# Optimization experiments

Measured on AMD Instinct MI355X. Metric: run time of the kernel, lower is better.

Reference implementation:

```python
"""Hybrid autoregressive decoder trunk of DEPTH layers.
Each layer: RMSNorm -> one combined input projection whose columns are split between
  (a) Mamba-2 SSD head group (z gate, x/B/C with depthwise causal conv, dt; chunked SSD scan; gated RMSNorm)
  (b) multi-scale causal pooling head group (4 channel groups, trailing means over 2/4/8/16 positions minus the token,
      per-group linear map, per-channel scale)
-> concatenation over head groups -> one output projection -> residual add;
RMSNorm -> gated MLP with a width-3 causal depthwise conv between up-projection and activation -> residual add;
per-layer input embedding p[i] projected to D_MODEL, times a sigmoid gate from the normalised residual -> residual add.
Final RMSNorm.
Inputs: x (BATCH, SEQ, D_MODEL), p (DEPTH, BATCH, SEQ, D_PLE), per-layer parameters stacked on a leading DEPTH axis.
Output: (BATCH, SEQ, D_MODEL).
"""
import math
import jax, jax.numpy as jnp
from jax import lax

D_MODEL = 1024
BATCH = 2
SEQ = 16384
DEPTH = 4

D_PLE = 256
SSD_WIDTH = 512
SSD_HEAD_DIM = 64
SSD_HEADS = SSD_WIDTH // SSD_HEAD_DIM
SSD_GROUPS = 2
SSD_STATE = 128
SSD_CONV = 4
SSD_CHUNK = 128
SSD_XBC = SSD_WIDTH + 2 * SSD_GROUPS * SSD_STATE
POOL_WINDOWS = (2, 4, 8, 16)
POOL_WIDTH = D_MODEL - SSD_WIDTH
POOL_GROUP = POOL_WIDTH // len(POOL_WINDOWS)
D_MIX = SSD_WIDTH + POOL_WIDTH
D_IN_PROJ = SSD_WIDTH + SSD_XBC + SSD_HEADS + POOL_WIDTH
D_FF = 2816
FFN_CONV = 3
EPS = 1e-6


def rmsnorm(x, g):
    xf = x.astype(jnp.float32)
    y = xf * lax.rsqrt(jnp.mean(xf * xf, axis=-1, keepdims=True) + EPS)
    return (y * g.astype(jnp.float32)).astype(x.dtype)


def causal_dwconv(x, w, b):
    k_taps = w.shape[0]
    s = x.shape[1]
    xp = jnp.pad(x, ((0, 0), (k_taps - 1, 0), (0, 0)))
    out = b + xp[:, 0:s] * w[0]
    for k in range(1, k_taps):
        out = out + xp[:, k:k + s] * w[k]
    return out


def segsum_exp(a):
    q = a.shape[-1]
    cs = jnp.cumsum(a, axis=-1)
    diff = cs[..., :, None] - cs[..., None, :]
    mask = jnp.tril(jnp.ones((q, q), dtype=bool))
    return jnp.exp(jnp.where(mask, diff, -jnp.inf))


def ssd_scan(x, dt, A, B, C):
    b, l, h, p = x.shape
    g, n = B.shape[-2:]
    e = h // g
    q = SSD_CHUNK
    c = l // q
    X = (x * dt[..., None]).reshape(b, c, q, g, e, p)
    a = (dt * A).reshape(b, c, q, g, e).transpose(0, 3, 4, 1, 2)
    Bc = B.reshape(b, c, q, g, n)
    Cc = C.reshape(b, c, q, g, n)
    a_cs = jnp.cumsum(a, axis=-1)
    CB = jnp.einsum('bclgn,bcsgn->bgcls', Cc, Bc)
    M = CB[:, :, None] * segsum_exp(a)
    y_diag = jnp.einsum('bgecls,bcsgep->bclgep', M, X)
    decay_states = jnp.exp(a_cs[..., -1:] - a_cs).transpose(0, 3, 4, 1, 2)
    states = jnp.einsum('bclgn,bclgep->bcgepn', Bc, X * decay_states[..., None])
    chunk_decay = jnp.exp(a_cs[..., -1])

    def step(s, inp):
        dec, st = inp
        return s * dec[..., None, None] + st, s

    init = jnp.zeros((b, g, e, p, n), jnp.float32)
    _, prev = lax.scan(step, init, (jnp.moveaxis(chunk_decay, -1, 0), jnp.moveaxis(states, 1, 0)))
    y_off = jnp.einsum('bclgn,cbgepn->bclgep', Cc, prev) * jnp.exp(a_cs).transpose(0, 3, 4, 1, 2)[..., None]
    return (y_diag + y_off).reshape(b, l, h, p)


def ssd_branch(z, xbc, dt_raw, conv_w, conv_b, dt_bias, a_log, d_skip, norm_g):
    b, s, _ = z.shape
    f32 = jnp.float32
    xbc = jax.nn.silu(causal_dwconv(xbc, conv_w, conv_b))
    xs, Bm, Cm = jnp.split(xbc, [SSD_WIDTH, SSD_WIDTH + SSD_GROUPS * SSD_STATE], axis=-1)
    dt = jax.nn.softplus(dt_raw.astype(f32) + dt_bias.astype(f32))
    A = -jnp.exp(a_log.astype(f32))
    xh = xs.astype(f32).reshape(b, s, SSD_HEADS, SSD_HEAD_DIM)
    y = ssd_scan(xh, dt, A,
                 Bm.astype(f32).reshape(b, s, SSD_GROUPS, SSD_STATE),
                 Cm.astype(f32).reshape(b, s, SSD_GROUPS, SSD_STATE))
    y = y + xh * d_skip.astype(f32)[:, None]
    y = y.reshape(b, s, SSD_WIDTH) * jax.nn.silu(z.astype(f32))
    gs = SSD_WIDTH // SSD_GROUPS
    y = rmsnorm(y.reshape(b, s, SSD_GROUPS, gs), norm_g.reshape(SSD_GROUPS, gs))
    return y.reshape(b, s, SSD_WIDTH).astype(z.dtype)


def pool_branch(u, pool_w, pool_scale):
    b, s, _ = u.shape
    f32 = jnp.float32
    uf = u.astype(f32).reshape(b, s, len(POOL_WINDOWS), POOL_GROUP)
    cs = jnp.cumsum(uf, axis=1)
    pos = jnp.arange(1, s + 1, dtype=f32)
    outs = []
    for gi, w in enumerate(POOL_WINDOWS):
        c = cs[:, :, gi]
        lag = jnp.pad(c, ((0, 0), (w, 0), (0, 0)))[:, :s]
        mean = (c - lag) / jnp.minimum(pos, float(w))[:, None]
        outs.append(mean - uf[:, :, gi])
    pooled = jnp.stack(outs, axis=2)
    mixed = jnp.einsum('bsgc,gcd->bsgd', pooled, pool_w.astype(f32))
    return (mixed.reshape(b, s, POOL_WIDTH) * pool_scale.astype(f32)).astype(u.dtype)


def conv_ffn(h, w_up, conv_w, conv_b, w_down):
    up = causal_dwconv(h @ w_up, conv_w, conv_b)
    gate, val = jnp.split(up, 2, axis=-1)
    return (jax.nn.gelu(gate) * val) @ w_down


def setup_inputs(seed: int = 0) -> dict:
    key = jax.random.key(seed)
    ks = jax.random.split(key, 24)
    f32 = jnp.float32
    L = DEPTH

    def nrm(k, shape, scale):
        return jax.random.normal(k, shape, f32) * scale

    def gain(k, shape):
        return 1.0 + 0.02 * jax.random.normal(k, shape, f32)

    dt0 = jnp.exp(jax.random.uniform(ks[5], (L, SSD_HEADS), f32, math.log(1e-3), math.log(1e-1)))
    return {
        'x': jax.random.normal(ks[0], (BATCH, SEQ, D_MODEL), f32),
        'p': jax.random.normal(ks[1], (DEPTH, BATCH, SEQ, D_PLE), f32),
        'mix_norm_g': gain(ks[2], (L, D_MODEL)),
        'w_in': nrm(ks[3], (L, D_MODEL, D_IN_PROJ), D_MODEL ** -0.5),
        'ssd_conv_w': nrm(ks[4], (L, SSD_CONV, SSD_XBC), SSD_CONV ** -0.5),
        'ssd_conv_b': nrm(ks[6], (L, SSD_XBC), 0.02),
        'ssd_dt_bias': dt0 + jnp.log(-jnp.expm1(-dt0)),
        'ssd_a_log': jnp.log(jax.random.uniform(ks[7], (L, SSD_HEADS), f32, 1.0, 16.0)),
        'ssd_d': gain(ks[8], (L, SSD_HEADS)),
        'ssd_norm_g': gain(ks[9], (L, SSD_WIDTH)),
        'pool_w': nrm(ks[10], (L, len(POOL_WINDOWS), POOL_GROUP, POOL_GROUP), POOL_GROUP ** -0.5),
        'pool_scale': gain(ks[11], (L, POOL_WIDTH)),
        'w_out': nrm(ks[12], (L, D_MIX, D_MODEL), D_MIX ** -0.5),
        'ffn_norm_g': gain(ks[13], (L, D_MODEL)),
        'ffn_w_up': nrm(ks[14], (L, D_MODEL, 2 * D_FF), D_MODEL ** -0.5),
        'ffn_conv_w': nrm(ks[15], (L, FFN_CONV, 2 * D_FF), FFN_CONV ** -0.5),
        'ffn_conv_b': nrm(ks[16], (L, 2 * D_FF), 0.02),
        'ffn_w_down': nrm(ks[17], (L, D_FF, D_MODEL), D_FF ** -0.5),
        'ple_norm_g': gain(ks[18], (L, D_MODEL)),
        'ple_w_gate': nrm(ks[19], (L, D_MODEL, D_MODEL), D_MODEL ** -0.5),
        'ple_w_proj': nrm(ks[20], (L, D_PLE, D_MODEL), D_PLE ** -0.5),
        'final_norm_g': gain(ks[21], (D_MODEL,)),
    }


def reference(x, p, mix_norm_g, w_in, ssd_conv_w, ssd_conv_b, ssd_dt_bias, ssd_a_log, ssd_d, ssd_norm_g,
              pool_w, pool_scale, w_out, ffn_norm_g, ffn_w_up, ffn_conv_w, ffn_conv_b, ffn_w_down,
              ple_norm_g, ple_w_gate, ple_w_proj, final_norm_g):
    h = x
    splits = [SSD_WIDTH, SSD_WIDTH + SSD_XBC, SSD_WIDTH + SSD_XBC + SSD_HEADS]
    for i in range(DEPTH):
        proj = rmsnorm(h, mix_norm_g[i]) @ w_in[i]
        z, xbc, dt_raw, u = jnp.split(proj, splits, axis=-1)
        y_ssd = ssd_branch(z, xbc, dt_raw, ssd_conv_w[i], ssd_conv_b[i], ssd_dt_bias[i],
                           ssd_a_log[i], ssd_d[i], ssd_norm_g[i])
        y_pool = pool_branch(u, pool_w[i], pool_scale[i])
        h = h + jnp.concatenate([y_ssd, y_pool], axis=-1) @ w_out[i]
        h = h + conv_ffn(rmsnorm(h, ffn_norm_g[i]), ffn_w_up[i], ffn_conv_w[i], ffn_conv_b[i], ffn_w_down[i])
        h = h + (p[i] @ ple_w_proj[i]) * jax.nn.sigmoid(rmsnorm(h, ple_norm_g[i]) @ ple_w_gate[i])
    return rmsnorm(h, final_norm_g)
```

## Files before the change

### kernel.hip

```cpp
#include <hip/hip_runtime.h>
#include <hip/hip_cooperative_groups.h>
#include <cstdio>
#include <cstdint>
namespace cg = cooperative_groups;
namespace pg8 {
#define PG8_LAS __attribute__((address_space(3)))
typedef unsigned short bf16_t;
typedef short bf16x8 __attribute__((ext_vector_type(8)));
typedef float f32x4 __attribute__((ext_vector_type(4)));
typedef unsigned u32x4 __attribute__((ext_vector_type(4)));
constexpr int BM = 256, BK = 64, HALF = 128, HTB = HALF * BK * 2  , STAGE_BYTES = 8 * HTB, NXCD = 8, WGM = 8;

__host__ __device__ __forceinline__ int lds_byte(int r, int c) { const int st = (r >> 4) * 2 + (c >> 5), rr = r & 15, cc = c & 31, ob = rr * 64 + cc * 2; return st * 1024 + (ob ^ (((ob >> 9) & 1) << 5)); }
__host__ __device__ __forceinline__ void stage_rc(int b, int& R, int& C) { const int st = b / 1024, sb = b % 1024, swz = sb ^ (((sb >> 9) & 1) << 5); R = (st >> 1) * 16 + swz / 64; C = (st & 1) * 32 + (swz % 64) / 2; }
__host__ __device__ __forceinline__ int perm32(int rho) { const int n = rho >> 4, i = rho & 15; return 8 * (i >> 2) + 4 * n + (i & 3); }

struct Unit { int pm, pn; };
struct Gemm { const bf16_t* A; const bf16_t* Bt; int M, N, K; };

struct StaticOrder {
    int nM, nN, nwg, G, c;
    __host__ __device__ void init(int M, int N, int G_, int c_) { nM = M / BM; nN = N / BM; nwg = nM * nN; G = G_; c = c_; }
    __host__ __device__ bool next(int i, Unit& u) const {
        const long L = (long)i * G + c; if (L >= nwg) return false;
// ... 268 lines not shown
                        u32x4 w; w.x = cvt_pk_bf16(v[0], v[1]); w.y = cvt_pk_bf16(v[2], v[3]); w.z = cvt_pk_bf16(v[4], v[5]); w.w = cvt_pk_bf16(v[6], v[7]);
                        *(u32x4*)(hb + off) = w;
                        const float r0 = bf_lo(w.x), r1v = bf_hi(w.x), r2 = bf_lo(w.y), r3 = bf_hi(w.y), r4 = bf_lo(w.z), r5 = bf_hi(w.z), r6 = bf_lo(w.w), r7 = bf_hi(w.w);
                        sq += ((r0 * r0 + r1v * r1v) + (r2 * r2 + r3 * r3)) + ((r4 * r4 + r5 * r5) + (r6 * r6 + r7 * r7)); }
                    sq += __shfl_xor(sq, 16); sq += __shfl_xor(sq, 32);
                    if (fq == 0) ssw[(size_t)row * 16 + u.pn * 4 + wc] = sq; } }
    }
};
template <bool UP> struct RsOrder : pg8::StaticOrder {
    const float* ss; LAS float* rsbuf; const float* cw; const float* cb; LAS float* pbuf; mutable int na;
    __device__ __forceinline__ void a_ready(const pg8::Unit& u) const {
        int t = threadIdx.x; asm volatile("" : "+v"(t));
        const int par = na & 1; ++na;
        if (UP) { const int qd = t >> 6, c = 2 * (t & 63);
            const float* src = ((qd & 3) == 3 ? cb : cw + (size_t)(qd & 3) * DUP) + (qd >> 2) * DFF + u.pn * 128 + c;
            const f32x2 v = *(const f32x2*)src;
            *(LAS f32x2*)(pbuf + par * 1024 + qd * 128 + c) = v; }
        if (t < 256) { rsbuf[par * 256 + t] = row_rstd(ss, u.pm * 256 + t); }
    }
};
__device__ __forceinline__ f32x2 gelu_tanh2(f32x2 v) {
    const f32x2 t = v * (v * v * 0.044715f + 1.0f), a = t * (-2.302208198f);
    f32x2 e; e.x = __builtin_amdgcn_exp2f(a.x); e.y = __builtin_amdgcn_exp2f(a.y);
    const f32x2 d = e + 1.0f; f32x2 r; r.x = __builtin_amdgcn_rcpf(d.x); r.y = __builtin_amdgcn_rcpf(d.y);
    return v * r;
}
struct EpiUp {
    static constexpr bool PERM = true, AFTER_DRAIN = false;
    bf16_t* act; const LAS float* rsbuf; const LAS float* pbuf; float* head; float* tail; mutable int ne;
    __device__ __forceinline__ void operator()(const f32x4 (&acc)[2][2][4][2], const pg8::Unit& u, int wr, int wc, int fr, int fq) const {
        const LAS float* pp = pbuf + (ne & 1) * 1024 + wc * 32 + 8 * fq; const LAS float* rp = rsbuf + (ne & 1) * 256 + wr * 64 + fr; ++ne;
        const int jg0 = u.pn * 128 + wc * 32 + 8 * fq, rb0 = u.pm * 256 + wr * 64 + fr;
#pragma unroll
        for (int ai = 0; ai < 2; ++ai) {
            const int rbase = rb0 + ai * 128, strip = u.pm * 4 + ai * 2 + wr;
            float rs[4];
#pragma unroll
            for (int m = 0; m < 4; ++m) rs[m] = rp[ai * 128 + m * 16];
            unsigned ow[4][4];
#pragma unroll
            for (int nj = 0; nj < 4; ++nj) {
                const int n = nj >> 1, j0 = 2 * (nj & 1), cl = 4 * n + j0, jg = jg0 + cl;
                const f32x2 w0g = *(const LAS f32x2*)(pp + cl), w1g = *(const LAS f32x2*)(pp + 128 + cl), w2g = *(const LAS f32x2*)(pp + 256 + cl), bg = *(const LAS f32x2*)(pp + 384 + cl);
                const f32x2 w0v = *(const LAS f32x2*)(pp + 512 + cl), w1v = *(const LAS f32x2*)(pp + 640 + cl), w2v = *(const LAS f32x2*)(pp + 768 + cl), bv = *(const LAS f32x2*)(pp + 896 + cl);
                f32x2 pg = {0.f, 0.f}, pv = {0.f, 0.f};
#pragma unroll
                for (int m = 0; m < 4; ++m) {
                    const float r1 = rs[m];
                    const f32x2 ag = {acc[ai][0][m][n][j0], acc[ai][0][m][n][j0 + 1]}, av = {acc[ai][1][m][n][j0], acc[ai][1][m][n][j0 + 1]};
                    const f32x2 xg = ag * r1, xv = av * r1;
                    if (m == 0 && fr < 2) { float* hp = head + ((size_t)(strip * 2 + fr)) * DUP + jg; *(f32x2*)hp = xg; *(f32x2*)(hp + DFF) = xv; }
                    if (m == 3 && fr >= 14) { float* tp = tail + ((size_t)(strip * 2 + fr - 14)) * DUP + jg; *(f32x2*)tp = xg; *(f32x2*)(tp + DFF) = xv; }
                    f32x2 g1, g2, v1, v2;
                    g1.x = dppf<0x111>(xg.x) + dppf<0x10F>(pg.x); g1.y = dppf<0x111>(xg.y) + dppf<0x10F>(pg.y);
                    g2.x = dppf<0x112>(xg.x) + dppf<0x10E>(pg.x); g2.y = dppf<0x112>(xg.y) + dppf<0x10E>(pg.y);
                    v1.x = dppf<0x111>(xv.x) + dppf<0x10F>(pv.x); v1.y = dppf<0x111>(xv.y) + dppf<0x10F>(pv.y);
                    v2.x = dppf<0x112>(xv.x) + dppf<0x10E>(pv.x); v2.y = dppf<0x112>(xv.y) + dppf<0x10E>(pv.y);
                    const f32x2 cgv = w2g * xg + (w1g * g1 + (w0g * g2 + bg));
                    const f32x2 cvv = w2v * xv + (w1v * v1 + (w0v * v2 + bv));
                    const f32x2 o = gelu_tanh2(cgv) * cvv;
                    ow[m][nj] = cvt_pk_bf16(o.x, o.y);
                    pg = xg; pv = xv; } }
#pragma unroll
            for (int m = 0; m < 4; ++m)
                if (!(m == 0 && fr < 2)) { u32x4 w; w.x = ow[m][0]; w.y = ow[m][1]; w.z = ow[m][2]; w.w = ow[m][3]; *(u32x4*)(act + (size_t)(rbase + 16 * m) * DFF + jg0) = w; } }
    }
};
__device__ __forceinline__ void tr_item(const float* W, int ldw, bf16_t* WT, int Kd, int k0, int n0, int sc0, const float* kscale, const float* nscale, LAS float* scr, int lane) {
#pragma unroll
    for (int i = 0; i < 32; ++i) { const int kk = 2 * i + (lane >> 5); float v = W[(size_t)(k0 + kk) * ldw + sc0 + (lane & 31)]; if (kscale) v *= kscale[k0 + kk]; scr[kk * 33 + (lane & 31)] = v; }
    LDS_FENCE();
    const int c = lane & 7;
#pragma unroll
    for (int j = 0; j < 4; ++j) { const int n = (lane >> 3) + 8 * j; const LAS float* s = scr + (8 * c) * 33 + n; const float ns = nscale ? nscale[sc0 + n] : 1.f;
        u32x4 o; o.x = cvt_pk_bf16(s[0] * ns, s[33] * ns); o.y = cvt_pk_bf16(s[2 * 33] * ns, s[3 * 33] * ns); o.z = cvt_pk_bf16(s[4 * 33] * ns, s[5 * 33] * ns); o.w = cvt_pk_bf16(s[6 * 33] * ns, s[7 * 33] * ns);
        *(u32x4*)(WT + (size_t)(n0 + n) * Kd + k0 + 8 * c) = o; }
    LDS_FENCE();
}
__device__ __forceinline__ void phase0(const Params& P, LAS unsigned char* lds, int G, int bid) {
    int tid_ = threadIdx.x; asm volatile("" : "+v"(tid_)); const int tid = tid_, lane = tid & 63, wave = tid >> 6;
    bf16_t* wt = (bf16_t*)(P.ws + OFF_WT);
    LAS float* scr = (LAS float*)(lds + wave * 8704);
    const int gw = bid * 8 + wave, NGW = G * 8;
    constexpr int IPL = 1024 + 512 + 2816 + 1408 + 512 + 128 + 32;
    for (int it = gw; it < NL * IPL; it += NGW) {
        const int l = it / IPL; int r = it % IPL;
        bf16_t* wl = wt + (size_t)l * WLAYER;
        const float* W; int ldw, Kd, kb, nb, sc0; bf16_t* WT; const float* ks = nullptr; const float* ns = nullptr;
        if (r < 1024) { W = P.w_in + (size_t)l * 1024 * 2056; ldw = 2056; Kd = 1024; WT = wl + WIN; ks = P.mix_g + l * 1024; kb = r / 64; nb = r % 64; sc0 = 32 * nb < 1536 ? 32 * nb : 32 * nb + 8; }
        else if ((r -= 1024) < 512) { W = P.w_out + (size_t)l * 1024 * 1024; ldw = 1024; Kd = 1024; WT = wl + WOUT; kb = r / 32; nb = r % 32; sc0 = 32 * nb; }
        else if ((r -= 512) < 2816) { W = P.w_up + (size_t)l * 1024 * DUP; ldw = DUP; Kd = 1024; WT = wl + WUP; ks = P.ffn_g + l * 1024; kb = r / 176; nb = r % 176;
            const int n0 = 32 * nb, pn = n0 >> 8, rr = n0 & 255; sc0 = rr < 128 ? 128 * pn + rr : DFF + 128 * pn + (rr - 128); }
        else if ((r -= 2816) < 1408) { W = P.w_down + (size_t)l * DFF * 1024; ldw = 1024; Kd = DFF; WT = wl + WDOWN; kb = r / 32; nb = r % 32; sc0 = 32 * nb; }
        else if ((r -= 1408) < 512) { W = P.w_gate + (size_t)l * 1024 * 1024; ldw = 1024; Kd = 1024; WT = wl + WGATE; ks = P.ple_g + l * 1024; kb = r / 32; nb = r % 32; sc0 = 32 * nb; }
        else if ((r -= 512) < 128) { W = P.w_ple + (size_t)l * DPLE * 1024; ldw = 1024; Kd = DPLE; WT = wl + WPLE; kb = r / 32; nb = r % 32; sc0 = 32 * nb; }
        else { r -= 128; const int gi = r >> 3, rr = r & 7; kb = rr >> 2; nb = rr & 3; W = P.pool_w + (size_t)(l * 4 + gi) * 128 * 128; ldw = 128; Kd = 128; WT = wl + WPOOL + gi * 128 * 128;
            ns = P.pool_scale + l * 512 + gi * 128; sc0 = 32 * nb; }
        tr_item(W, ldw, WT, Kd, 64 * kb, 32 * nb, sc0, ks, ns, scr, lane);
    }
    for (int idx = bid * 512 + tid; idx < NL * 16 * 1024; idx += G * 512) {
        const int l = idx >> 14, j = (idx >> 10) & 15, k = idx & 1023;
        const float v = j < 8 ? P.w_in[(size_t)l * 1024 * 2056 + (size_t)k * 2056 + 1536 + j] * P.mix_g[l * 1024 + k] : 0.f;
        wt[(size_t)l * WLAYER + WDT + j * 1024 + k] = f2bf(v);
    }
    {
        const f32x4* ps = (const f32x4*)P.p; bf16_t* pb = (bf16_t*)P.out; const int NT = G * 512; constexpr int NV = NL * T * DPLE / 4;
        for (int idx = bid * 512 + tid; idx < NV; idx += 8 * NT) {
            f32x4 v[8];
#pragma unroll
            for (int k = 0; k < 8; ++k) if (idx + k * NT < NV) v[k] = __builtin_nontemporal_load(ps + idx + k * NT);
#pragma unroll
            for (int k = 0; k < 8; ++k) if (idx + k * NT < NV) { u32x2 w; w.x = cvt_pk_bf16(v[k].x, v[k].y); w.y = cvt_pk_bf16(v[k].z, v[k].w); *(u32x2*)(pb + (size_t)(idx + k * NT) * 4) = w; }
        }
    }
    bf16_t* hb0 = (bf16_t*)(P.ws + OFF_HB0); float* ss0 = (float*)(P.ws + OFF_SS);
    for (int row = gw; row < T; row += NGW) {
        const f32x4* xr = (const f32x4*)(P.x + (size_t)row * D) + lane; float s = 0.f;
#pragma unroll
        for (int j = 0; j < 4; ++j) { const f32x4 v = xr[64 * j]; s += (v.x * v.x + v.y * v.y) + (v.z * v.z + v.w * v.w);
            u32x2 w; w.x = cvt_pk_bf16(v.x, v.y); w.y = cvt_pk_bf16(v.z, v.w); *(u32x2*)(hb0 + (size_t)row * D + 4 * lane + 256 * j) = w; }
        s = wave_sum(s);
        if (lane < 16) ss0[(size_t)row * 16 + lane] = lane == 0 ? s : 0.f;
    }
}

#define MFMA32(a, b, c) __builtin_amdgcn_mfma_f32_32x32x16_bf16((a), (b), (c), 0, 0, 0)
__device__ __forceinline__ void conv_load(const bf16_t* proj, long row0, int tl0, bool seqstart, int pcol, unsigned (&v)[11]) {
#pragma unroll
    for (int i = 0; i < 11; ++i) { const int tl = tl0 - 3 + i; v[i] = (tl >= 0 || !seqstart) ? *(const unsigned*)(proj + (size_t)(row0 + tl) * NPROJ + pcol) : 0u; }
}
__device__ __forceinline__ void conv_apply(const unsigned (&v)[11], const float* cw, const float* cb, int xch, float (&o0)[8], float (&o1)[8]) {
    const f32x2 w0 = *(const f32x2*)(cw + xch), w1 = *(const f32x2*)(cw + 1024 + xch), w2 = *(const f32x2*)(cw + 2048 + xch), w3 = *(const f32x2*)(cw + 3072 + xch), bb = *(const f32x2*)(cb + xch);
#pragma unroll
    for (int i = 0; i < 8; ++i) {
        const float a = bb.x + w0.x * bf_lo(v[i]) + w1.x * bf_lo(v[i + 1]) + w2.x * bf_lo(v[i + 2]) + w3.x * bf_lo(v[i + 3]);
        const float b = bb.y + w0.y * bf_hi(v[i]) + w1.y * bf_hi(v[i + 1]) + w2.y * bf_hi(v[i + 2]) + w3.y * bf_hi(v[i + 3]);
        o0[i] = silu_f(a); o1[i] = silu_f(b); }
}
__device__ __forceinline__ float chunk_cumsum(LAS float* dtT, LAS float* acs, int wave, int lane, float Ah) {
    float last = 0.f;
    if (wave < 4) {
        const float a0 = dtT[wave * 128 + 2 * lane] * Ah, a1 = dtT[wave * 128 + 2 * lane + 1] * Ah; float v = a0 + a1;
#pragma unroll
        for (int o = 1; o < 64; o <<= 1) { const float t = __shfl_up(v, o); if (lane >= o) v += t; }
        acs[wave * 128 + 2 * lane] = v - a1; acs[wave * 128 + 2 * lane + 1] = v;
        last = __shfl(v, 63);
    }
    return last;
}
struct SsdCtx { const bf16_t* proj; const bf16_t* hb; const float* ss; const bf16_t* wdt; const float* cw; const float* cb; const float* dt_bias; const float* a_log; const float* d_skip; const float* norm_g;
                bf16_t* states; float* dtbuf; float* cdecay; bf16_t* mix; const bf16_t* pwt; };

__device__ __forceinline__ void ssd_s1_job(const SsdCtx& C, LAS unsigned char* lds, int b, int c, int g) {
    int tid_ = threadIdx.x; asm volatile("" : "+v"(tid_)); const int tid = tid_, lane = tid & 63, wave = tid >> 6;
    LAS bf16_t* XdT = (LAS bf16_t*)lds; LAS bf16_t* BT = (LAS bf16_t*)(lds + 256 * PIT * 2);
    LAS float* dtT = (LAS float*)(lds + 139264); LAS float* acs = dtT + 512;
    const long row0 = (long)b * SEQ + c * 128;
    {
        pg8::f32x4 acc = {0.f, 0.f, 0.f, 0.f};
        const bf16_t* ar = C.hb + (size_t)(row0 + 16 * wave + (lane & 15)) * D + 8 * (lane >> 4);
        const bf16_t* br = C.wdt + (size_t)(lane & 15) * D + 8 * (lane >> 4);
#pragma unroll 1
        for (int kb = 0; kb < 4; ++kb) {
            bf16x8 a[8], bb[8];
#pragma unroll
            for (int i = 0; i < 8; ++i) { a[i] = __builtin_nontemporal_load((const bf16x8*)(ar + 256 * kb + 32 * i)); bb[i] = *(const bf16x8*)(br + 256 * kb + 32 * i); }
#pragma unroll
            for (int i = 0; i < 8; ++i) acc = __builtin_amdgcn_mfma_f32_16x16x32_bf16(a[i], bb[i], acc, 0, 0, 0);
        }
        const int head = lane & 15;
        if (head >= 4 * g && head < 4 * g + 4) {
            const float bias = C.dt_bias[head];
#pragma unroll
            for (int rg = 0; rg < 4; ++rg) { const int tok = 16 * wave + 4 * (lane >> 4) + rg; const float rs = row_rstd(C.ss, (int)(row0 + tok));
                const float dt = softplus_f(acc[rg] * rs + bias); dtT[(head - 4 * g) * 128 + tok] = dt; C.dtbuf[(size_t)(row0 + tok) * 8 + head] = dt; } }
    }
    __syncthreads();
    {
        const float Ah = wave < 4 ? -__expf(C.a_log[4 * g + wave]) : 0.f;
        const float last = chunk_cumsum(dtT, acs, wave, lane, Ah);
        if (wave < 4 && lane == 0) C.cdecay[(size_t)(b * 128 + c) * 8 + 4 * g + wave] = __expf(last);
    }
    __syncthreads();
#pragma unroll 1
    for (int bt = 0; bt < 2; ++bt) {
        unsigned v[3][11];
#pragma unroll
        for (int k = 0; k < 3; ++k) { const int idx = tid + 512 * (3 * bt + k), cp = idx % 192, r = idx / 192; const int xch = cp < 128 ? g * 256 + 2 * cp : 512 + g * 128 + 2 * (cp - 128);
            conv_load(C.proj, row0, 8 * r, c == 0, 512 + xch, v[k]); }
#pragma unroll
        for (int k = 0; k < 3; ++k) { const int idx = tid + 512 * (3 * bt + k), cp = idx % 192, r = idx / 192; const bool isx = cp < 128;
            const int xch = isx ? g * 256 + 2 * cp : 512 + g * 128 + 2 * (cp - 128);
            float o0[8], o1[8];
            conv_apply(v[k], C.cw, C.cb, xch, o0, o1);
            if (isx) { const int hh = cp >> 5; const float al = acs[hh * 128 + 127];
#pragma unroll
                for (int i = 0; i < 8; ++i) { const float sc = dtT[hh * 128 + 8 * r + i] * __expf(al - acs[hh * 128 + 8 * r + i]); o0[i] *= sc; o1[i] *= sc; } }
            LAS bf16_t* dst = isx ? XdT + (2 * cp) * PIT + 8 * r : BT + (2 * (cp - 128)) * PIT + 8 * r;
            u32x4 w0, w1; w0.x = cvt_pk_bf16(o0[0], o0[1]); w0.y = cvt_pk_bf16(o0[2], o0[3]); w0.z = cvt_pk_bf16(o0[4], o0[5]); w0.w = cvt_pk_bf16(o0[6], o0[7]);
            w1.x = cvt_pk_bf16(o1[0], o1[1]); w1.y = cvt_pk_bf16(o1[2], o1[3]); w1.z = cvt_pk_bf16(o1[4], o1[5]); w1.w = cvt_pk_bf16(o1[6], o1[7]);
            *(LAS u32x4*)dst = w0; *(LAS u32x4*)(dst + PIT) = w1; }
    }
    __syncthreads();
    {
        const int hh = wave >> 1, nh = wave & 1, r = lane & 31, hq = lane >> 5;
        f32x16 acc[2][2];
#pragma unroll
        for (int i = 0; i < 2; ++i)
#pragma unroll
            for (int j = 0; j < 2; ++j)
#pragma unroll
                for (int e = 0; e < 16; ++e) acc[i][j][e] = 0.f;
#pragma unroll 2
        for (int ks = 0; ks < 8; ++ks) {
            bf16x8 a[2], bb[2];
#pragma unroll
            for (int i = 0; i < 2; ++i) { a[i] = *(const LAS bf16x8*)(XdT + (64 * hh + 32 * i + r) * PIT + 16 * ks + 8 * hq); bb[i] = *(const LAS bf16x8*)(BT + (64 * nh + 32 * i + r) * PIT + 16 * ks + 8 * hq); }
#pragma unroll
            for (int i = 0; i < 2; ++i)
#pragma unroll
                for (int j = 0; j < 2; ++j) acc[i][j] = MFMA32(a[i], bb[j], acc[i][j]);
        }
        bf16_t* st = C.states + ((size_t)(b * 128 + c) * 8 + 4 * g + hh) * 64 * 128;
#pragma unroll
        for (int i = 0; i < 2; ++i)
#pragma unroll
            for (int j = 0; j < 2; ++j)
#pragma unroll
                for (int e = 0; e < 16; ++e) { const int p = 32 * i + (e & 3) + 8 * (e >> 2) + 4 * hq, n = 64 * nh + 32 * j + r; st[p * 128 + n] = f2bf(acc[i][j][e]); }
    }
    __syncthreads();
}

template <int W> __device__ __forceinline__ void pool_fill(const bf16_t* proj, long row0, bool seqstart, int gi, LAS bf16_t* Pl, int tid) {
    const int cp = tid & 63, run = tid >> 6, pcol = 1536 + gi * 128 + 2 * cp;
    float u0[31], u1[31];
#pragma unroll
    for (int i = 0; i < 31; ++i) { const int tl = 16 * run - 15 + i; const unsigned v = (tl >= 0 || !seqstart) ? *(const unsigned*)(proj + (size_t)(row0 + tl) * NPROJ + pcol) : 0u; u0[i] = bf_lo(v); u1[i] = bf_hi(v); }
    float s0 = 0.f, s1 = 0.f;
#pragma unroll
    for (int j = 1; j < W; ++j) { s0 += u0[15 - j]; s1 += u1[15 - j]; }
#pragma unroll
    for (int i = 0; i < 16; ++i) {
        s0 += u0[15 + i]; s1 += u1[15 + i];
        const int tl = 16 * run + i; const float dv = seqstart ? (float)(tl + 1 < W ? tl + 1 : W) : (float)W; const float inv = 1.f / dv;
        *(LAS unsigned*)(Pl + tl * PIT + 2 * cp) = cvt_pk_bf16(s0 * inv - u0[15 + i], s1 * inv - u1[15 + i]);
        s0 -= u0[15 + i - (W - 1)]; s1 -= u1[15 + i - (W - 1)];
    }
}
__device__ __forceinline__ void pool_job(const SsdCtx& C, LAS unsigned char* lds, int tb, int gi) {
    int tid_ = threadIdx.x; asm volatile("" : "+v"(tid_)); const int tid = tid_, lane = tid & 63, wave = tid >> 6;
    LAS bf16_t* Pl = (LAS bf16_t*)lds; LAS bf16_t* Wp = (LAS bf16_t*)(lds + 128 * PIT * 2);
    const long row0 = (long)tb * 128; const bool seqstart = (tb & 127) == 0;
    for (int i = tid; i < 2048; i += 512) { const int d = i >> 4, c8 = i & 15; *(LAS u32x4*)(Wp + d * PIT + 8 * c8) = *(const u32x4*)(C.pwt + (size_t)gi * 16384 + d * 128 + 8 * c8); }
    if (gi == 0) pool_fill<2>(C.proj, row0, seqstart, gi, Pl, tid); else if (gi == 1) pool_fill<4>(C.proj, row0, seqstart, gi, Pl, tid);
    else if (gi == 2) pool_fill<8>(C.proj, row0, seqstart, gi, Pl, tid); else pool_fill<16>(C.proj, row0, seqstart, gi, Pl, tid);
    __syncthreads();
    {
        const int mi = wave >> 1, r = lane & 31, hq = lane >> 5;
        f32x16 acc[2];
#pragma unroll
        for (int j = 0; j < 2; ++j)
#pragma unroll
            for (int e = 0; e < 16; ++e) acc[j][e] = 0.f;
#pragma unroll 2
        for (int ks = 0; ks < 8; ++ks) {
            const bf16x8 a = *(const LAS bf16x8*)(Pl + (32 * mi + r) * PIT + 16 * ks + 8 * hq);
#pragma unroll
            for (int j = 0; j < 2; ++j) { const int ni = 2 * (wave & 1) + j; const bf16x8 bb = *(const LAS bf16x8*)(Wp + (32 * ni + r) * PIT + 16 * ks + 8 * hq); acc[j] = MFMA32(a, bb, acc[j]); }
        }
#pragma unroll
        for (int j = 0; j < 2; ++j) { const int ni = 2 * (wave & 1) + j;
#pragma unroll
            for (int e = 0; e < 16; ++e) { const int tl = 32 * mi + (e & 3) + 8 * (e >> 2) + 4 * hq; C.mix[(size_t)(row0 + tl) * D + 512 + gi * 128 + 32 * ni + r] = f2bf(acc[j][e]); } }
    }
    __syncthreads();
}

__device__ __forceinline__ void scan_phase(bf16_t* states, const float* cdecay, int G, int bid) {
    int tid_ = threadIdx.x; asm volatile("" : "+v"(tid_));
    for (int idx = bid * 512 + tid_; idx < 2 * 8 * 64 * 128; idx += G * 512) {
        const int n = idx & 127, p = (idx >> 7) & 63, h = (idx >> 13) & 7, b = idx >> 16;
        bf16_t* sp = states + ((size_t)b * 128 * 8 + h) * 8192 + p * 128 + n; const float* dp = cdecay + (size_t)b * 128 * 8 + h;
        float s = 0.f;
        for (int c0 = 0; c0 < 128; c0 += 16) {
            float v[16], d[16];
#pragma unroll
            for (int i = 0; i < 16; ++i) { v[i] = bf2f(sp[(size_t)(c0 + i) * 8 * 8192]); d[i] = dp[(c0 + i) * 8]; }
#pragma unroll
            for (int i = 0; i < 16; ++i) { sp[(size_t)(c0 + i) * 8 * 8192] = f2bf(s); s = s * d[i] + v[i]; }
        }
    }
}
__device__ __forceinline__ void ssd_s3_job(const SsdCtx& C, LAS unsigned char* lds, int b, int c, int g) {
    int tid_ = threadIdx.x; asm volatile("" : "+v"(tid_)); const int tid = tid_, lane = tid & 63, wave = tid >> 6;
    LAS bf16_t* Cn = (LAS bf16_t*)lds; LAS bf16_t* CBm = (LAS bf16_t*)(lds + 128 * PIT * 2); LAS bf16_t* Bn = (LAS bf16_t*)(lds + 256 * PIT * 2); LAS bf16_t* XT = Bn;
    LAS float* dtT = (LAS float*)(lds + 139264); LAS float* acs = dtT + 512; LAS float* red = dtT + 1024;
    const long row0 = (long)b * SEQ + c * 128;
    { const int tok = tid >> 2, hh = tid & 3; dtT[hh * 128 + tok] = C.dtbuf[(size_t)(row0 + tok) * 8 + 4 * g + hh]; }
    __syncthreads();
    { const float Ah = wave < 4 ? -__expf(C.a_log[4 * g + wave]) : 0.f; (void)chunk_cumsum(dtT, acs, wave, lane, Ah); }
    {
        unsigned v[4][11];
#pragma unroll
        for (int k = 0; k < 4; ++k) { const int idx = tid + 512 * k, cp = idx & 127, r = idx >> 7; const int xch = cp < 64 ? 512 + g * 128 + 2 * cp : 768 + g * 128 + 2 * (cp - 64);
            conv_load(C.proj, row0, 8 * r, c == 0, 512 + xch, v[k]); }
#pragma unroll
        for (int k = 0; k < 4; ++k) { const int idx = tid + 512 * k, cp = idx & 127, r = idx >> 7; const bool isB = cp < 64;
            const int xch = isB ? 512 + g * 128 + 2 * cp : 768 + g * 128 + 2 * (cp - 64);
            float o0[8], o1[8];
            conv_apply(v[k], C.cw, C.cb, xch, o0, o1);
            LAS bf16_t* dst = (isB ? Bn + 2 * cp : Cn + 2 * (cp - 64)) + (8 * r) * PIT;
#pragma unroll
            for (int i = 0; i < 8; ++i) *(LAS unsigned*)(dst + i * PIT) = cvt_pk_bf16(o0[i], o1[i]); }
    }
    unsigned vx[4][11];
#pragma unroll
    for (int k = 0; k < 4; ++k) { const int idx = tid + 512 * k, cp = idx & 127, r = idx >> 7; conv_load(C.proj, row0, 8 * r, c == 0, 512 + g * 256 + 2 * cp, vx[k]); }
    __syncthreads();
    {
        const int mi = wave >> 1, r = lane & 31, hq = lane >> 5;
        f32x16 acc[2];
#pragma unroll
        for (int j = 0; j < 2; ++j)
#pragma unroll
            for (int e = 0; e < 16; ++e) acc[j][e] = 0.f;
#pragma unroll 2
        for (int ks = 0; ks < 8; ++ks) {
            const bf16x8 a = *(const LAS bf16x8*)(Cn + (32 * mi + r) * PIT + 16 * ks + 8 * hq);
#pragma unroll
            for (int j = 0; j < 2; ++j) { const int ni = 2 * (wave & 1) + j; const bf16x8 bb = *(const LAS bf16x8*)(Bn + (32 * ni + r) * PIT + 16 * ks + 8 * hq); acc[j] = MFMA32(a, bb, acc[j]); }
        }
#pragma unroll
        for (int j = 0; j < 2; ++j) { const int ni = 2 * (wave & 1) + j;
#pragma unroll
            for (int e = 0; e < 16; ++e) { const int l = 32 * mi + (e & 3) + 8 * (e >> 2) + 4 * hq; CBm[l * PIT + 32 * ni + r] = f2bf(acc[j][e]); } }
    }
    __syncthreads();
#pragma unroll
    for (int k = 0; k < 4; ++k) { const int idx = tid + 512 * k, cp = idx & 127, r = idx >> 7; const int xch = g * 256 + 2 * cp;
        float o0[8], o1[8];
        conv_apply(vx[k], C.cw, C.cb, xch, o0, o1);
        LAS bf16_t* dst = XT + (2 * cp) * PIT + 8 * r;
        u32x4 w0, w1; w0.x = cvt_pk_bf16(o0[0], o0[1]); w0.y = cvt_pk_bf16(o0[2], o0[3]); w0.z = cvt_pk_bf16(o0[4], o0[5]); w0.w = cvt_pk_bf16(o0[6], o0[7]);
        w1.x = cvt_pk_bf16(o1[0], o1[1]); w1.y = cvt_pk_bf16(o1[2], o1[3]); w1.z = cvt_pk_bf16(o1[4], o1[5]); w1.w = cvt_pk_bf16(o1[6], o1[7]);
        *(LAS u32x4*)dst = w0; *(LAS u32x4*)(dst + PIT) = w1; }
    __syncthreads();
    const int hh = wave >> 1, lh = wave & 1, r = lane & 31, hq = lane >> 5, h = 4 * g + hh;
    f32x16 acc[2][2];
#pragma unroll
    for (int i = 0; i < 2; ++i)
#pragma unroll
        for (int j = 0; j < 2; ++j)
#pragma unroll
            for (int e = 0; e < 16; ++e) acc[i][j][e] = 0.f;
    constexpr int ZP = 264;
    LAS bf16_t* zbuf = (LAS bf16_t*)lds;
    u32x4 zr[8];
#pragma unroll
// ... 129 lines not shown
    volatile LAS unsigned* st;
};

__device__ __forceinline__ XcdBarrier xcd_barrier_post(unsigned* bar, volatile LAS unsigned* st) {
    XcdBarrier b; b.bar = bar; b.x = xb_xcc_id(); b.st = st;
    if (threadIdx.x == 0) (void)xb_add(&bar[XB_XCNT(b.x)], 1u);
    return b;
}
__device__ __forceinline__ void xcd_barrier_complete(unsigned* bar, unsigned x, unsigned& nloc, unsigned& nx) {
    const unsigned G = gridDim.x * gridDim.y * gridDim.z;
    unsigned sum, cnt, mine, sp = 0u;
    for (;;) {
        sum = 0u; cnt = 0u; mine = 0u;
#pragma unroll
        for (unsigned j = 0; j < 16; ++j) { const unsigned c = xb_ld(&bar[XB_XCNT(j)]); sum += c; cnt += (c > 0u) ? 1u : 0u; mine = (j == x) ? c : mine; }
        if (sum == G) break;
        __builtin_amdgcn_s_sleep(1);
        if ((++sp & 255u) == 0u) { if (xb_ld(&bar[XB_TMO])) break; if (sp > XB_SPIN_CAP) { atomicAdd(&bar[XB_TMO], 1u); break; } }
    }
    nloc = mine > 0u ? mine : 1u; nx = cnt > 0u ? cnt : 1u;
}

__device__ __forceinline__ void xcd_barrier(const XcdBarrier& b) {
    asm volatile("s_waitcnt vmcnt(0)" ::: "memory");
    __syncthreads();
    if (threadIdx.x == 0) {
        unsigned* bar = b.bar;
        __builtin_amdgcn_s_waitcnt(0);
        unsigned nloc = b.st[0], nx = b.st[1];
        if (nloc == 0u) { xcd_barrier_complete(bar, b.x, nloc, nx); b.st[0] = nloc; b.st[1] = nx; }
        const unsigned old = xb_add(&bar[XB_XSUB(b.x)], 1u);
        const unsigned gen = old / nloc;
        if (old + 1u == (gen + 1u) * nloc) {
            __builtin_amdgcn_fence(__ATOMIC_RELEASE, "agent");
            asm volatile("s_waitcnt vmcnt(0)" ::: "memory");
            const unsigned og = xb_add(&bar[XB_TOP], 1u);
            const unsigned tg = og / nx;
            if (og + 1u == (tg + 1u) * nx) xb_add(&bar[XB_TOPGEN], 1u);
            else XB_SPIN(xb_ld(&bar[XB_TOPGEN]) == tg, bar);
            __builtin_amdgcn_fence(__ATOMIC_ACQUIRE, "agent");
            xb_add(&bar[XB_XGEN(b.x)], 1u);
            asm volatile("s_waitcnt vmcnt(0)" ::: "memory");
        } else {
            XB_SPIN(xb_ld(&bar[XB_XGEN(b.x)]) == gen, bar);
            __builtin_amdgcn_fence(__ATOMIC_ACQUIRE, "agent");
            asm volatile("s_waitcnt vmcnt(0)" ::: "memory");
        }
    }
    __syncthreads();
}


__global__ __launch_bounds__(512, 2) void hymba_fwd(Params P) {
    extern __shared__ __attribute__((aligned(16))) unsigned char shm[];
    LAS unsigned char* lds = (LAS unsigned char*)shm;
    cg::grid_group grid = cg::this_grid();
    const int G = (int)gridDim.x, bid = (int)blockIdx.x;
    bf16_t* hbuf[2] = {(bf16_t*)(P.ws + OFF_HB0), (bf16_t*)(P.ws + OFF_HB1)};
    float* ssbuf[2] = {(float*)(P.ws + OFF_SS), (float*)(P.ws + OFF_SS) + (size_t)T * 16};
    bf16_t* wt = (bf16_t*)(P.ws + OFF_WT);
    bf16_t* proj = (bf16_t*)(P.ws + OFF_R); bf16_t* act = proj; bf16_t* states = (bf16_t*)(P.ws + OFF_ST);
    bf16_t* mix = (bf16_t*)(P.ws + OFF_MIX); bf16_t* qb = mix; float* head = (float*)(P.ws + OFF_MIX); float* tail = (float*)(P.ws + OFF_TAIL);
    bf16_t* pball = (bf16_t*)P.out;
    float* dtbuf = (float*)(P.ws + OFF_DT); float* cdecay = (float*)(P.ws + OFF_CD);
    pg8::StaticOrder S;
    volatile LAS unsigned* xst = (volatile LAS unsigned*)(lds + LDS_BYTES - 16);
    if (threadIdx.x == 0) { xst[0] = 0u; xst[1] = 0u; }
    __syncthreads();
    const XcdBarrier xb = xcd_barrier_post((unsigned*)(P.ws + OFF_BAR), xst);

    phase0(P, lds, G, bid);
    grid.sync();
    int cur = 0;
#pragma unroll 1
    for (int l = 0; l < NL; ++l) {
        const bf16_t* wl = wt + (size_t)l * WLAYER;
        bf16_t* hb = cur ? hbuf[1] : hbuf[0]; bf16_t* hbn = cur ? hbuf[0] : hbuf[1];
        float* ss = cur ? ssbuf[1] : ssbuf[0]; float* ssn = cur ? ssbuf[0] : ssbuf[1];
        { RsOrder<false> SR; SR.init(T, NPROJ, G, bid); SR.ss = ss; SR.rsbuf = (LAS float*)(lds + 139264); SR.cw = nullptr; SR.cb = nullptr; SR.pbuf = nullptr; SR.na = 0;
          EpiIn E{proj, (const LAS float*)(lds + 139264), 0}; pg8::gemm_phase<EpiIn, RsOrder<false>, true, true>(lds, pg8::Gemm{hb, wl + WIN, T, NPROJ, D}, SR, E); }
        xcd_barrier(xb);
        SsdCtx C{proj, hb, ss, wl + WDT, P.conv_w + (size_t)l * 4 * 1024, P.conv_b + (size_t)l * 1024, P.dt_bias + l * 8, P.a_log + l * 8, P.d_skip + l * 8, P.norm_g + l * 512,
                 states, dtbuf, cdecay, mix, wl + WPOOL};
        for (int job = bid; job < 512 + 1024; job += G) {
            if (job < 512) ssd_s1_job(C, lds, job >> 8, (job >> 1) & 127, job & 1);
            else { const int j = job - 512; pool_job(C, lds, j >> 2, j & 3); }
        }
        xcd_barrier(xb);
        scan_phase(states, cdecay, G, bid);
        xcd_barrier(xb);
        for (int job = bid; job < 512; job += G) ssd_s3_job(C, lds, job >> 8, (job >> 1) & 127, job & 1);
        xcd_barrier(xb);
        { S.init(T, D, G, bid); EpiRes<false> E{hb, hb, ss, nullptr, nullptr}; pg8::gemm_phase<EpiRes<false>, pg8::StaticOrder, true, true>(lds, pg8::Gemm{mix, wl + WOUT, T, D, D}, S, E); }
        xcd_barrier(xb);
        { RsOrder<true> SU; SU.init(T, DUP, G, bid); SU.ss = ss; SU.rsbuf = (LAS float*)(lds + 139264); SU.cw = P.fconv_w + (size_t)l * 3 * DUP; SU.cb = P.fconv_b + (size_t)l * DUP; SU.pbuf = (LAS float*)(lds + 131072); SU.na = 0;
          EpiUp E{act, (const LAS float*)(lds + 139264), (const LAS float*)(lds + 131072), head, tail, 0}; pg8::gemm_phase<EpiUp, RsOrder<true>, true, true>(lds, pg8::Gemm{hb, wl + WUP, T, DUP, D}, SU, E); }
        xcd_barrier(xb);
        fixup_phase(P, l, act, head, tail, G, bid);
        xcd_barrier(xb);
        { S.init(T, D, G, bid); EpiRes<false> E{hb, hb, ss, nullptr, nullptr}; pg8::gemm_phase<EpiRes<false>, pg8::StaticOrder, true, true>(lds, pg8::Gemm{act, wl + WDOWN, T, D, DFF}, S, E); }
        { S.init(T, D, G, bid); EpiQ E{qb}; pg8::gemm_phase<EpiQ, pg8::StaticOrder, true, true>(lds, pg8::Gemm{pball + (size_t)l * T * DPLE, wl + WPLE, T, D, DPLE}, S, E); }
        xcd_barrier(xb);
        { S.init(T, D, G, bid); EpiRes<true> E{hb, hbn, ssn, ss, qb}; pg8::gemm_phase<EpiRes<true>, pg8::StaticOrder, true, true>(lds, pg8::Gemm{hb, wl + WGATE, T, D, D}, S, E); }
        xcd_barrier(xb);
        cur ^= 1;
    }
    {
        const int lane = threadIdx.x & 63, wave = threadIdx.x >> 6;
        const float* ss = cur ? ssbuf[1] : ssbuf[0]; const bf16_t* hb = cur ? hbuf[1] : hbuf[0];
        for (int row = bid * 8 + wave; row < T; row += G * 8) {
            const float rs = row_rstd(ss, row); const u32x2* hr = (const u32x2*)(hb + (size_t)row * D) + lane; f32x4* xr = (f32x4*)(P.out + (size_t)row * D) + lane; const f32x4* gr = (const f32x4*)P.final_g + lane;
#pragma unroll
            for (int j = 0; j < 4; ++j) { const u32x2 hh = hr[64 * j]; const f32x4 gg = gr[64 * j]; f32x4 v = {bf_lo(hh.x), bf_hi(hh.x), bf_lo(hh.y), bf_hi(hh.y)}; v = v * rs * gg; xr[64 * j] = v; }
        }
    }
}

extern "C" void kernel_launch(void* const* d_in, const int* in_sizes, int n_in, void* d_out, int out_size, void* d_ws, size_t ws_size, hipStream_t stream) {
    static int grid = 0;
    if (grid == 0) {
        if (n_in != 22 || ws_size < WS_END) { fprintf(stderr, "kernel_launch: unexpected inputs (n_in %d, ws %zu, need %zu)\n", n_in, ws_size, (size_t)WS_END); grid = -1; return; }
        int dev = 0, cus = 0, per_cu = 0;
        (void)hipGetDevice(&dev); (void)hipDeviceGetAttribute(&cus, hipDeviceAttributeMultiprocessorCount, dev);
        if (hipFuncSetAttribute((const void*)hymba_fwd, hipFuncAttributeMaxDynamicSharedMemorySize, LDS_BYTES) != hipSuccess) { fprintf(stderr, "kernel_launch: hipFuncSetAttribute failed\n"); grid = -1; return; }
        if (hipOccupancyMaxActiveBlocksPerMultiprocessor(&per_cu, (const void*)hymba_fwd, 512, LDS_BYTES) != hipSuccess || per_cu < 1) { fprintf(stderr, "kernel_launch: occupancy query says %d blocks per CU\n", per_cu); per_cu = 1; }
        (void)hipGetLastError();
        grid = cus;
    }
    if (grid < 0) return;
    Params p{};
    const float** pp = (const float**)&p;
    for (int i = 0; i < 22; ++i) pp[i] = (const float*)d_in[i];
    p.out = (float*)d_out; p.ws = (unsigned char*)d_ws;
    if (hipMemsetAsync((char*)d_ws + OFF_BAR, 0, 16384, stream) != hipSuccess) { fprintf(stderr, "kernel_launch: memset failed\n"); return; }
    void* args[] = {&p};
    hipError_t e = hipLaunchCooperativeKernel((const void*)hymba_fwd, dim3(grid), dim3(512), args, LDS_BYTES, stream);
    if (e != hipSuccess) fprintf(stderr, "cooperative launch failed: %s (grid %d)\n", hipGetErrorString(e), grid);
}
```

Measured before the change: 4.780 ms.

## Fold pooling linear map and scale into output projection weights

The per-group pooling linear map and per-channel scale are pre-multiplied into the pool columns of the output projection weight during the weight-preparation phase. The pool job then only computes the trailing-mean-minus-token values and writes them straight into the mix buffer, with no per-tile MFMA matmul or weight staging in LDS. This removes a per-layer small GEMM and cuts pool job count, at the cost of an extra fp32 128x128 by 128x1024 product per group in setup and a change in rounding, since the fused weight is rounded to bf16 once.

New measurement: 4.782 ms, median of 2. About the same (+0.1%).

```diff
diff --git a/kernel.hip b/kernel.hip
--- a/kernel.hip
+++ b/kernel.hip
@@ -374,21 +374,43 @@
     bf16_t* wt = (bf16_t*)(P.ws + OFF_WT);
     LAS float* scr = (LAS float*)(lds + wave * 8704);
     const int gw = bid * 8 + wave, NGW = G * 8;
-    constexpr int IPL = 1024 + 512 + 2816 + 1408 + 512 + 128 + 32;
+    constexpr int IPL = 1024 + 256 + 2816 + 1408 + 512 + 128;
     for (int it = gw; it < NL * IPL; it += NGW) {
         const int l = it / IPL; int r = it % IPL;
         bf16_t* wl = wt + (size_t)l * WLAYER;
         const float* W; int ldw, Kd, kb, nb, sc0; bf16_t* WT; const float* ks = nullptr; const float* ns = nullptr;
         if (r < 1024) { W = P.w_in + (size_t)l * 1024 * 2056; ldw = 2056; Kd = 1024; WT = wl + WIN; ks = P.mix_g + l * 1024; kb = r / 64; nb = r % 64; sc0 = 32 * nb < 1536 ? 32 * nb : 32 * nb + 8; }
-        else if ((r -= 1024) < 512) { W = P.w_out + (size_t)l * 1024 * 1024; ldw = 1024; Kd = 1024; WT = wl + WOUT; kb = r / 32; nb = r % 32; sc0 = 32 * nb; }
-        else if ((r -= 512) < 2816) { W = P.w_up + (size_t)l * 1024 * DUP; ldw = DUP; Kd = 1024; WT = wl + WUP; ks = P.ffn_g + l * 1024; kb = r / 176; nb = r % 176;
+        else if ((r -= 1024) < 256) { W = P.w_out + (size_t)l * 1024 * 1024; ldw = 1024; Kd = 1024; WT = wl + WOUT; kb = r / 32; nb = r % 32; sc0 = 32 * nb; }
+        else if ((r -= 256) < 2816) { W = P.w_up + (size_t)l * 1024 * DUP; ldw = DUP; Kd = 1024; WT = wl + WUP; ks = P.ffn_g + l * 1024; kb = r / 176; nb = r % 176;
             const int n0 = 32 * nb, pn = n0 >> 8, rr = n0 & 255; sc0 = rr < 128 ? 128 * pn + rr : DFF + 128 * pn + (rr - 128); }
         else if ((r -= 2816) < 1408) { W = P.w_down + (size_t)l * DFF * 1024; ldw = 1024; Kd = DFF; WT = wl + WDOWN; kb = r / 32; nb = r % 32; sc0 = 32 * nb; }
         else if ((r -= 1408) < 512) { W = P.w_gate + (size_t)l * 1024 * 1024; ldw = 1024; Kd = 1024; WT = wl + WGATE; ks = P.ple_g + l * 1024; kb = r / 32; nb = r % 32; sc0 = 32 * nb; }
-        else if ((r -= 512) < 128) { W = P.w_ple + (size_t)l * DPLE * 1024; ldw = 1024; Kd = DPLE; WT = wl + WPLE; kb = r / 32; nb = r % 32; sc0 = 32 * nb; }
-        else { r -= 128; const int gi = r >> 3, rr = r & 7; kb = rr >> 2; nb = rr & 3; W = P.pool_w + (size_t)(l * 4 + gi) * 128 * 128; ldw = 128; Kd = 128; WT = wl + WPOOL + gi * 128 * 128;
-            ns = P.pool_scale + l * 512 + gi * 128; sc0 = 32 * nb; }
+        else { r -= 512; W = P.w_ple + (size_t)l * DPLE * 1024; ldw = 1024; Kd = DPLE; WT = wl + WPLE; kb = r / 32; nb = r % 32; sc0 = 32 * nb; }
         tr_item(W, ldw, WT, Kd, 64 * kb, 32 * nb, sc0, ks, ns, scr, lane);
+    }
+    __syncthreads();
+    for (int job = bid; job < NL * 64; job += G) {
+        const int l = job >> 6, gi = (job >> 4) & 3, nc = job & 15;
+        LAS float* pwl = (LAS float*)lds;
+        const float* pw = P.pool_w + (size_t)(l * 4 + gi) * 128 * 128; const float* sc = P.pool_scale + l * 512 + gi * 128;
+        for (int i = tid; i < 4096; i += 512) { f32x4 v = *(const f32x4*)(pw + 4 * i); const f32x4 s4 = *(const f32x4*)(sc + ((4 * i) & 127)); v = v * s4; *(LAS f32x4*)(pwl + 4 * i) = v; }
+        __syncthreads();
+        const int n = nc * 64 + lane, cg = wave;
+        const float* wo = P.w_out + (size_t)l * 1024 * 1024 + (size_t)(512 + gi * 128) * 1024 + n;
+        float a[16];
+#pragma unroll
+        for (int jj = 0; jj < 16; ++jj) a[jj] = 0.f;
+#pragma unroll 2
+        for (int d4 = 0; d4 < 32; ++d4) {
+            const float w0 = wo[(size_t)(4 * d4) * 1024], w1 = wo[(size_t)(4 * d4 + 1) * 1024], w2 = wo[(size_t)(4 * d4 + 2) * 1024], w3 = wo[(size_t)(4 * d4 + 3) * 1024];
+#pragma unroll
+            for (int jj = 0; jj < 16; ++jj) { const f32x4 p4 = *(const LAS f32x4*)(pwl + (cg * 16 + jj) * 128 + 4 * d4); a[jj] += (p4.x * w0 + p4.y * w1) + (p4.z * w2 + p4.w * w3); }
+        }
+        u32x4 o0, o1; o0.x = cvt_pk_bf16(a[0], a[1]); o0.y = cvt_pk_bf16(a[2], a[3]); o0.z = cvt_pk_bf16(a[4], a[5]); o0.w = cvt_pk_bf16(a[6], a[7]);
+        o1.x = cvt_pk_bf16(a[8], a[9]); o1.y = cvt_pk_bf16(a[10], a[11]); o1.z = cvt_pk_bf16(a[12], a[13]); o1.w = cvt_pk_bf16(a[14], a[15]);
+        bf16_t* dst = wt + (size_t)l * WLAYER + WOUT + (size_t)n * 1024 + 512 + gi * 128 + cg * 16;
+        *(u32x4*)dst = o0; *(u32x4*)(dst + 8) = o1;
+        __syncthreads();
     }
     for (int idx = bid * 512 + tid; idx < NL * 16 * 1024; idx += G * 512) {
         const int l = idx >> 14, j = (idx >> 10) & 15, k = idx & 1023;
@@ -524,7 +546,7 @@
     __syncthreads();
 }
 
-template <int W> __device__ __forceinline__ void pool_fill(const bf16_t* proj, long row0, bool seqstart, int gi, LAS bf16_t* Pl, int tid) {
+template <int W> __device__ __forceinline__ void pool_fill(const bf16_t* proj, long row0, bool seqstart, int gi, bf16_t* mix, int tid) {
     const int cp = tid & 63, run = tid >> 6, pcol = 1536 + gi * 128 + 2 * cp;
     float u0[31], u1[31];
 #pragma unroll
@@ -536,37 +558,15 @@
     for (int i = 0; i < 16; ++i) {
         s0 += u0[15 + i]; s1 += u1[15 + i];
         const int tl = 16 * run + i; const float dv = seqstart ? (float)(tl + 1 < W ? tl + 1 : W) : (float)W; const float inv = 1.f / dv;
-        *(LAS unsigned*)(Pl + tl * PIT + 2 * cp) = cvt_pk_bf16(s0 * inv - u0[15 + i], s1 * inv - u1[15 + i]);
+        *(unsigned*)(mix + (size_t)(row0 + tl) * D + 512 + gi * 128 + 2 * cp) = cvt_pk_bf16(s0 * inv - u0[15 + i], s1 * inv - u1[15 + i]);
         s0 -= u0[15 + i - (W - 1)]; s1 -= u1[15 + i - (W - 1)];
     }
 }
-__device__ __forceinline__ void pool_job(const SsdCtx& C, LAS unsigned char* lds, int tb, int gi) {
-    int tid_ = threadIdx.x; asm volatile("" : "+v"(tid_)); const int tid = tid_, lane = tid & 63, wave = tid >> 6;
-    LAS bf16_t* Pl = (LAS bf16_t*)lds; LAS bf16_t* Wp = (LAS bf16_t*)(lds + 128 * PIT * 2);
+__device__ __forceinline__ void pool_job(const SsdCtx& C, int tb) {
+    int tid_ = threadIdx.x; asm volatile("" : "+v"(tid_)); const int tid = tid_;
     const long row0 = (long)tb * 128; const bool seqstart = (tb & 127) == 0;
-    for (int i = tid; i < 2048; i += 512) { const int d = i >> 4, c8 = i & 15; *(LAS u32x4*)(Wp + d * PIT + 8 * c8) = *(const u32x4*)(C.pwt + (size_t)gi * 16384 + d * 128 + 8 * c8); }
-    if (gi == 0) pool_fill<2>(C.proj, row0, seqstart, gi, Pl, tid); else if (gi == 1) pool_fill<4>(C.proj, row0, seqstart, gi, Pl, tid);
-    else if (gi == 2) pool_fill<8>(C.proj, row0, seqstart, gi, Pl, tid); else pool_fill<16>(C.proj, row0, seqstart, gi, Pl, tid);
-    __syncthreads();
-    {
-        const int mi = wave >> 1, r = lane & 31, hq = lane >> 5;
-        f32x16 acc[2];
-#pragma unroll
-        for (int j = 0; j < 2; ++j)
-#pragma unroll
-            for (int e = 0; e < 16; ++e) acc[j][e] = 0.f;
-#pragma unroll 2
-        for (int ks = 0; ks < 8; ++ks) {
-            const bf16x8 a = *(const LAS bf16x8*)(Pl + (32 * mi + r) * PIT + 16 * ks + 8 * hq);
-#pragma unroll
-            for (int j = 0; j < 2; ++j) { const int ni = 2 * (wave & 1) + j; const bf16x8 bb = *(const LAS bf16x8*)(Wp + (32 * ni + r) * PIT + 16 * ks + 8 * hq); acc[j] = MFMA32(a, bb, acc[j]); }
-        }
-#pragma unroll
-        for (int j = 0; j < 2; ++j) { const int ni = 2 * (wave & 1) + j;
-#pragma unroll
-            for (int e = 0; e < 16; ++e) { const int tl = 32 * mi + (e & 3) + 8 * (e >> 2) + 4 * hq; C.mix[(size_t)(row0 + tl) * D + 512 + gi * 128 + 32 * ni + r] = f2bf(acc[j][e]); } }
-    }
-    __syncthreads();
+    pool_fill<2>(C.proj, row0, seqstart, 0, C.mix, tid); pool_fill<4>(C.proj, row0, seqstart, 1, C.mix, tid);
+    pool_fill<8>(C.proj, row0, seqstart, 2, C.mix, tid); pool_fill<16>(C.proj, row0, seqstart, 3, C.mix, tid);
 }
 
 __device__ __forceinline__ void scan_phase(bf16_t* states, const float* cdecay, int G, int bid) {
@@ -862,9 +862,9 @@
         xcd_barrier(xb);
         SsdCtx C{proj, hb, ss, wl + WDT, P.conv_w + (size_t)l * 4 * 1024, P.conv_b + (size_t)l * 1024, P.dt_bias + l * 8, P.a_log + l * 8, P.d_skip + l * 8, P.norm_g + l * 512,
                  states, dtbuf, cdecay, mix, wl + WPOOL};
-        for (int job = bid; job < 512 + 1024; job += G) {
+        for (int job = bid; job < 512 + 256; job += G) {
             if (job < 512) ssd_s1_job(C, lds, job >> 8, (job >> 1) & 127, job & 1);
-            else { const int j = job - 512; pool_job(C, lds, j >> 2, j & 3); }
+            else pool_job(C, job - 512);
         }
         xcd_barrier(xb);
         scan_phase(states, cdecay, G, bid);
```
